# Performance work log

Hardware: AMD Instinct MI355X
Metric: run time of the kernel (lower is better)

The kernel has to match this reference:

```python
"""Hybrid parallel-head-group backbone for a diffusion / flow-matching generator.

Two layers of one trunk. Each layer: adaLN-modulated RMSNorm -> ONE combined input
projection whose columns are split among three token mixers run in parallel on the same
normalised input:
  A) multi-head latent attention (low-rank q and kv compression, decoupled shared rotary key),
  B) grouped-query attention with per-head RMS-normalised q/k and 2-D axial rotary positions,
  C) Conformer convolution module (pointwise GLU -> depthwise conv width 31 -> LayerNorm -> swish -> pointwise),
each multiplied by its own SiLU gate path (Mamba-style widening), concatenated over head groups,
and mapped by ONE output projection; gated residual add. Context tokens are an un-noised prefix
that share all layer weights, are modulated by c_ctx, and read only context tokens; latent
queries attend in one softmax over all latent keys plus all context keys.

Inputs: x (BATCH, SEQ, D_MODEL), c (BATCH, D_MODEL), ctx (BATCH, CTX_LEN, D_MODEL), c_ctx (D_MODEL,),
plus per-layer parameters stacked on a leading DEPTH axis.
Output: latent stream (BATCH, SEQ, D_MODEL).
"""
import jax, jax.numpy as jnp
from jax import lax

D_MODEL = 1024
BATCH = 8
SEQ = 4096
DEPTH = 2

CTX_LEN = 256
GRID_W = 64
Q_BLOCK = 128
ROPE_THETA = 10000.0
EPS = 1e-6

MLA_HEADS = 6
MLA_Q_RANK = 256
MLA_KV_RANK = 128
MLA_NOPE = 64
MLA_ROPE = 32
MLA_V = 64
MLA_WIDTH = MLA_HEADS * MLA_V
GQA_HEADS = 6
GQA_KV_HEADS = 2
GQA_HEAD_DIM = 64
GQA_WIDTH = GQA_HEADS * GQA_HEAD_DIM
CONV_CH = 256
CONV_K = 31
MIX_WIDTH = MLA_WIDTH + GQA_WIDTH + CONV_CH

L_MLA_KV = 0
L_MLA_KR = L_MLA_KV + MLA_KV_RANK
L_GQA_K = L_MLA_KR + MLA_ROPE
L_GQA_V = L_GQA_K + GQA_KV_HEADS * GQA_HEAD_DIM
KV_COLS = L_GQA_V + GQA_KV_HEADS * GQA_HEAD_DIM
OFF_MLA_Q = 0
OFF_KV = OFF_MLA_Q + MLA_Q_RANK
OFF_GQA_Q = OFF_KV + KV_COLS
OFF_CONV = OFF_GQA_Q + GQA_WIDTH
OFF_GATE = OFF_CONV + 2 * CONV_CH
IN_COLS = OFF_GATE + MIX_WIDTH


def rms_norm(x, g):
    xf = x.astype(jnp.float32)
    y = xf * lax.rsqrt(jnp.mean(xf * xf, axis=-1, keepdims=True) + EPS)
    return (y * g.astype(jnp.float32)).astype(x.dtype)


def layer_norm(x, g, b):
    xf = x.astype(jnp.float32)
    mu = jnp.mean(xf, axis=-1, keepdims=True)
    var = jnp.mean(jnp.square(xf - mu), axis=-1, keepdims=True)
    y = (xf - mu) * lax.rsqrt(var + EPS) * g.astype(jnp.float32) + b.astype(jnp.float32)
    return y.astype(x.dtype)


def rope_1d(x, pos):
    half = x.shape[-1] // 2
    freqs = ROPE_THETA ** (-jnp.arange(half, dtype=jnp.float32) / half)
    ang = pos.astype(jnp.float32)[:, None] * freqs[None, :]
    cos = jnp.cos(ang)[None, :, None, :]
    sin = jnp.sin(ang)[None, :, None, :]
    xf = x.astype(jnp.float32)
    x1, x2 = xf[..., :half], xf[..., half:]
    return jnp.concatenate([x1 * cos - x2 * sin, x1 * sin + x2 * cos], axis=-1).astype(x.dtype)


def axial_rope(x, row, col):
    r = x.shape[-1] // 2
    return jnp.concatenate([rope_1d(x[..., :r], row), rope_1d(x[..., r:], col)], axis=-1)


def block_attention(q, k, v):
    """Bidirectional softmax attention swept over 128-query blocks.
    q (B,S,H,D), k (B,T,G,D), v (B,T,G,Dv) with H = G*R query heads per kv head.
    Returns (B, S, H*Dv)."""
    B, S, H, D = q.shape
    G = k.shape[2]
    R = H // G
    Dv = v.shape[-1]
    scale = D ** -0.5
    nblk = S // Q_BLOCK
    qb = q.reshape(B, nblk, Q_BLOCK, G, R, D).transpose(1, 0, 2, 3, 4, 5)

    def one_block(qi):
        s = jnp.einsum('bqgrd,bkgd->bgrqk', qi, k).astype(jnp.float32) * scale
        p = jax.nn.softmax(s, axis=-1).astype(v.dtype)
        return jnp.einsum('bgrqk,bkgv->bqgrv', p, v)

    o = lax.map(one_block, qb)
    return o.transpose(1, 0, 2, 3, 4, 5).reshape(B, S, H * Dv)


def mla_query(p, q_norm, w_uq, row, col):
    B, T = p.shape[:2]
    cq = rms_norm(p[..., OFF_MLA_Q:OFF_MLA_Q + MLA_Q_RANK], q_norm)
    q = (cq @ w_uq).reshape(B, T, MLA_HEADS, MLA_NOPE + MLA_ROPE)
    if row is not None:
        q = jnp.concatenate([q[..., :MLA_NOPE], axial_rope(q[..., MLA_NOPE:], row, col)], axis=-1)
    return q


def mla_keys_values(pkv, kv_norm, w_ukv, row, col):
    B, T = pkv.shape[:2]
    ckv = rms_norm(pkv[..., L_MLA_KV:L_MLA_KR], kv_norm)
    kv = (ckv @ w_ukv).reshape(B, T, MLA_HEADS, MLA_NOPE + MLA_V)
    k_nope, v = kv[..., :MLA_NOPE], kv[..., MLA_NOPE:]
    k_rope = pkv[..., L_MLA_KR:L_GQA_K][:, :, None, :]
    if row is not None:
        k_rope = axial_rope(k_rope, row, col)
    k_rope = jnp.broadcast_to(k_rope, (B, T, MLA_HEADS, MLA_ROPE))
    return jnp.concatenate([k_nope, k_rope], axis=-1), v


def gqa_query(p, q_norm, row, col):
    B, T = p.shape[:2]
    q = rms_norm(p[..., OFF_GQA_Q:OFF_CONV].reshape(B, T, GQA_HEADS, GQA_HEAD_DIM), q_norm)
    if row is not None:
        q = axial_rope(q, row, col)
    return q


def gqa_keys_values(pkv, k_norm, row, col):
    B, T = pkv.shape[:2]
    k = rms_norm(pkv[..., L_GQA_K:L_GQA_V].reshape(B, T, GQA_KV_HEADS, GQA_HEAD_DIM), k_norm)
    if row is not None:
        k = axial_rope(k, row, col)
    v = pkv[..., L_GQA_V:KV_COLS].reshape(B, T, GQA_KV_HEADS, GQA_HEAD_DIM)
    return k, v


def conformer_conv(u, dw_w, dw_b, ln_w, ln_b, pw_w, pw_b):
    a, g = jnp.split(u, 2, axis=-1)
    y = a * jax.nn.sigmoid(g)
    y = lax.conv_general_dilated(
        y, dw_w[:, None, :], window_strides=(1,),
        padding=((CONV_K // 2, CONV_K // 2),),
        dimension_numbers=('NWC', 'WIO', 'NWC'),
        feature_group_count=CONV_CH) + dw_b
    y = jax.nn.silu(layer_norm(y, ln_w, ln_b))
    return y @ pw_w + pw_b


def hybrid_layer(x, ctx, c, c_ctx, row, col, last,
                 norm_w, w_mod, b_mod, w_in, mla_q_norm, mla_w_uq, mla_kv_norm, mla_w_ukv,
                 gqa_q_norm, gqa_k_norm, conv_dw_w, conv_dw_b, conv_ln_w, conv_ln_b,
                 conv_pw_w, conv_pw_b, w_out):
    shift, scale, gate = jnp.split(jax.nn.silu(c) @ w_mod + b_mod, 3, axis=-1)
    shift_c, scale_c, gate_c = jnp.split(jax.nn.silu(c_ctx) @ w_mod + b_mod, 3, axis=-1)
    h = rms_norm(x, norm_w) * (1.0 + scale[:, None, :]) + shift[:, None, :]
    hc = rms_norm(ctx, norm_w) * (1.0 + scale_c) + shift_c

    p = h @ w_in
    if last:
        pc_kv = hc @ w_in[:, OFF_KV:OFF_GQA_Q]
    else:
        pc = hc @ w_in
        pc_kv = pc[..., OFF_KV:OFF_GQA_Q]
    p_kv = p[..., OFF_KV:OFF_GQA_Q]

    k_mla_c, v_mla_c = mla_keys_values(pc_kv, mla_kv_norm, mla_w_ukv, None, None)
    k_gqa_c, v_gqa_c = gqa_keys_values(pc_kv, gqa_k_norm, None, None)

    k_mla, v_mla = mla_keys_values(p_kv, mla_kv_norm, mla_w_ukv, row, col)
    q_mla = mla_query(p, mla_q_norm, mla_w_uq, row, col)
    o_mla = block_attention(q_mla, jnp.concatenate([k_mla, k_mla_c], axis=1),
                            jnp.concatenate([v_mla, v_mla_c], axis=1))
    k_gqa, v_gqa = gqa_keys_values(p_kv, gqa_k_norm, row, col)
    q_gqa = gqa_query(p, gqa_q_norm, row, col)
    o_gqa = block_attention(q_gqa, jnp.concatenate([k_gqa, k_gqa_c], axis=1),
                            jnp.concatenate([v_gqa, v_gqa_c], axis=1))
    o_conv = conformer_conv(p[..., OFF_CONV:OFF_GATE], conv_dw_w, conv_dw_b,
                            conv_ln_w, conv_ln_b, conv_pw_w, conv_pw_b)
    y = jnp.concatenate([o_mla, o_gqa, o_conv], axis=-1) * jax.nn.silu(p[..., OFF_GATE:])
    x_new = x + gate[:, None, :] * (y @ w_out)

    if last:
        return x_new, ctx

    oc_mla = block_attention(mla_query(pc, mla_q_norm, mla_w_uq, None, None), k_mla_c, v_mla_c)
    oc_gqa = block_attention(gqa_query(pc, gqa_q_norm, None, None), k_gqa_c, v_gqa_c)
    oc_conv = conformer_conv(pc[..., OFF_CONV:OFF_GATE], conv_dw_w, conv_dw_b,
                             conv_ln_w, conv_ln_b, conv_pw_w, conv_pw_b)
    yc = jnp.concatenate([oc_mla, oc_gqa, oc_conv], axis=-1) * jax.nn.silu(pc[..., OFF_GATE:])
    ctx_new = ctx + gate_c * (yc @ w_out)
    return x_new, ctx_new


def setup_inputs(seed: int = 0) -> dict:
    key = jax.random.key(seed)
    ks = jax.random.split(key, 24)
    f32 = jnp.float32
    nrm = lambda k, shape, s: jax.random.normal(k, shape, f32) * s
    L, D = DEPTH, D_MODEL
    return {
        'x': nrm(ks[0], (BATCH, SEQ, D), 1.0),
        'c': nrm(ks[1], (BATCH, D), 1.0),
        'ctx': nrm(ks[2], (BATCH, CTX_LEN, D), 1.0),
        'c_ctx': nrm(ks[3], (D,), 1.0),
        'norm_w': 1.0 + nrm(ks[4], (L, D), 0.05),
        'w_mod': nrm(ks[5], (L, D, 3 * D), 0.5 * D ** -0.5),
        'b_mod': nrm(ks[6], (L, 3 * D), 0.02),
        'w_in': nrm(ks[7], (L, D, IN_COLS), D ** -0.5),
        'mla_q_norm': 1.0 + nrm(ks[8], (L, MLA_Q_RANK), 0.05),
        'mla_w_uq': nrm(ks[9], (L, MLA_Q_RANK, MLA_HEADS * (MLA_NOPE + MLA_ROPE)), MLA_Q_RANK ** -0.5),
        'mla_kv_norm': 1.0 + nrm(ks[10], (L, MLA_KV_RANK), 0.05),
        'mla_w_ukv': nrm(ks[11], (L, MLA_KV_RANK, MLA_HEADS * (MLA_NOPE + MLA_V)), MLA_KV_RANK ** -0.5),
        'gqa_q_norm': 1.0 + nrm(ks[12], (L, GQA_HEAD_DIM), 0.05),
        'gqa_k_norm': 1.0 + nrm(ks[13], (L, GQA_HEAD_DIM), 0.05),
        'conv_dw_w': nrm(ks[14], (L, CONV_K, CONV_CH), CONV_K ** -0.5),
        'conv_dw_b': nrm(ks[15], (L, CONV_CH), 0.02),
        'conv_ln_w': 1.0 + nrm(ks[16], (L, CONV_CH), 0.05),
        'conv_ln_b': nrm(ks[17], (L, CONV_CH), 0.02),
        'conv_pw_w': nrm(ks[18], (L, CONV_CH, CONV_CH), CONV_CH ** -0.5),
        'conv_pw_b': nrm(ks[19], (L, CONV_CH), 0.02),
        'w_out': nrm(ks[20], (L, MIX_WIDTH, D), MIX_WIDTH ** -0.5),
        'final_norm_w': 1.0 + nrm(ks[21], (D,), 0.05),
    }


def reference(x, c, ctx, c_ctx, norm_w, w_mod, b_mod, w_in, mla_q_norm, mla_w_uq, mla_kv_norm,
              mla_w_ukv, gqa_q_norm, gqa_k_norm, conv_dw_w, conv_dw_b, conv_ln_w, conv_ln_b,
              conv_pw_w, conv_pw_b, w_out, final_norm_w):
    S = x.shape[1]
    rows = S // GRID_W
    row = jnp.repeat(jnp.arange(rows, dtype=jnp.int32), GRID_W)
    col = jnp.tile(jnp.arange(GRID_W, dtype=jnp.int32), rows)
    for l in range(DEPTH):
        x, ctx = hybrid_layer(
            x, ctx, c, c_ctx, row, col, l == DEPTH - 1,
            norm_w[l], w_mod[l], b_mod[l], w_in[l], mla_q_norm[l], mla_w_uq[l],
            mla_kv_norm[l], mla_w_ukv[l], gqa_q_norm[l], gqa_k_norm[l],
            conv_dw_w[l], conv_dw_b[l], conv_ln_w[l], conv_ln_b[l],
            conv_pw_w[l], conv_pw_b[l], w_out[l])
    return rms_norm(x, final_norm_w)
```

## Files before the change

kernel.hip:

```cpp
#include <hip/hip_runtime.h>
#include <hip/hip_cooperative_groups.h>
#include <cstdio>
#include <cstdint>
namespace cg = cooperative_groups;

#define DEVI __device__ __forceinline__
typedef unsigned short bfu;
typedef __attribute__((ext_vector_type(8))) short bf16x8;
typedef __attribute__((ext_vector_type(4))) short s16x4;
typedef __attribute__((ext_vector_type(16))) float f32x16;
typedef __attribute__((ext_vector_type(4))) float f32x4;
typedef __attribute__((ext_vector_type(4))) unsigned u32x4;
typedef __attribute__((ext_vector_type(2))) unsigned u32x2;

constexpr int NB = 8, SEQ = 4096, DM = 1024, CTX = 256, TK = SEQ + CTX;
constexpr int ML = NB * SEQ, MC = NB * CTX, MT = ML + MC;
constexpr int INC = 2592, INP = 2816;
constexpr int NTHR = 512;
constexpr float EPS = 1e-6f;
constexpr float LOG2E = 1.4426950408889634f;
constexpr float QS_M = 0.10206207261596575f * LOG2E;
constexpr float QS_G = 0.125f * LOG2E;
constexpr int PC_MLAQ = 0, PC_KV = 256, PC_KR = 384, PC_GK = 416, PC_GV = 544, PC_GQ = 672, PC_CONV = 1056, PC_GATE = 1568;

// ... 16 lines not shown
constexpr size_t O_VM = O_KM + (size_t)NB * 6 * TK * 96 * 2;
constexpr size_t O_QG = O_VM + (size_t)NB * 6 * TK * 64 * 2;
constexpr size_t O_KG = O_QG + (size_t)NB * 6 * TK * 64 * 2;
constexpr size_t O_VG = O_KG + (size_t)NB * 2 * TK * 64 * 2;
constexpr size_t O_Z = O_VG + (size_t)NB * 2 * TK * 64 * 2;
constexpr size_t O_BAR = O_Z + (size_t)MT * 256 * 2;
constexpr size_t O_D = O_QM;
static_assert((size_t)MT * 1024 * 2 <= O_VM - O_QM, "d does not fit");
constexpr size_t O_XBAR = O_BAR + 256;
constexpr size_t O_END = O_XBAR + 3456 * 4;

struct Params {
  const float *x, *c, *ctx, *c_ctx, *norm_w, *w_mod, *b_mod, *w_in, *mla_q_norm, *mla_w_uq, *mla_kv_norm, *mla_w_ukv, *gqa_q_norm, *gqa_k_norm,
      *conv_dw_w, *conv_dw_b, *conv_ln_w, *conv_ln_b, *conv_pw_w, *conv_pw_b, *w_out, *final_norm_w;
  float* out;
  char* ws;
};

DEVI unsigned short f2bf(float f) { unsigned u = __float_as_uint(f); u += 0x7fffu + ((u >> 16) & 1u); return (unsigned short)(u >> 16); }
DEVI float bf2f(unsigned short h) { return __uint_as_float(((unsigned)h) << 16); }
DEVI unsigned pk2(float lo, float hi) { return (unsigned)f2bf(lo) | ((unsigned)f2bf(hi) << 16); }
DEVI unsigned cvtpk(float lo, float hi) { unsigned r; asm volatile("v_cvt_pk_bf16_f32 %0, %1, %2" : "=v"(r) : "v"(lo), "v"(hi)); return r; }
DEVI float bflo(unsigned w) { return __uint_as_float(w << 16); }
DEVI float bfhi(unsigned w) { return __uint_as_float(w & 0xffff0000u); }
DEVI int otid(int wv) { int t = (wv << 6) | (int)__builtin_amdgcn_mbcnt_hi(~0u, __builtin_amdgcn_mbcnt_lo(~0u, 0u)); asm volatile("" : "+v"(t)); return t; }
DEVI int obid() { int t = blockIdx.x; asm volatile("" : "+s"(t)); return t; }
DEVI char* ows(const char* p) { char* q = const_cast<char*>(p); asm volatile("" : "+s"(q)); return q; }
template <int X> DEVI float swz_xor(float v) { return __int_as_float(__builtin_amdgcn_ds_swizzle(__float_as_int(v), (X << 10) | 0x1f)); }
DEVI float wsum(float v) {
  v += swz_xor<1>(v); v += swz_xor<2>(v); v += swz_xor<4>(v); v += swz_xor<8>(v); v += swz_xor<16>(v);
  auto rr = __builtin_amdgcn_permlane32_swap(__float_as_uint(v), __float_as_uint(v), false, false);
  return __uint_as_float(rr[0]) + __uint_as_float(rr[1]);
}
DEVI float siluf(float v) { return v / (1.f + __expf(-v)); }
DEVI int crow(int r, int hi) { return (r & 3) + 8 * (r >> 2) + 4 * hi; }
DEVI f32x16 mfma32(bf16x8 a, bf16x8 b, f32x16 c) { return __builtin_amdgcn_mfma_f32_32x32x16_bf16(a, b, c, 0, 0, 0); }

DEVI void rowinfo(int row, int& b, int& t, int& v) {
  if (row < ML) { b = row >> 12; t = row & 4095; v = b; }
  else { int rc = row - ML; b = rc >> 8; t = SEQ + (rc & 255); v = 8; }
}

DEVI void prep_transpose(const float* __restrict__ src, bfu* __restrict__ dst, int K, int N, int Npad, const float* __restrict__ gk, int gtid, int gthreads) {
  const int items = Npad * (K / 8);
  for (int i = gtid; i < items; i += gthreads) {
    const int n = i % Npad, k8 = i / Npad;
    u32x4 w = {0u, 0u, 0u, 0u};
    if (n < N) {
      float v[8];
#pragma unroll
      for (int j = 0; j < 8; ++j) { float s = src[(size_t)(k8 * 8 + j) * N + n]; if (gk) s *= gk[k8 * 8 + j]; v[j] = s; }
      w[0] = pk2(v[0], v[1]); w[1] = pk2(v[2], v[3]); w[2] = pk2(v[4], v[5]); w[3] = pk2(v[6], v[7]);
    }
    *reinterpret_cast<u32x4*>(dst + (size_t)n * K + k8 * 8) = w;
  }
}

DEVI void sincos_d(double a, float& c, float& s) {
  const double TWO_PI = 6.283185307179586476925286766559;
  double k = rint(a / TWO_PI);
  double r = a - k * TWO_PI;
  double r2 = r * r, ts = r, ss = r, tc = 1.0, cc = 1.0;
#pragma unroll
  for (int n = 1; n <= 14; ++n) {
    ts *= -r2 / (double)((2 * n) * (2 * n + 1)); ss += ts;
    tc *= -r2 / (double)((2 * n - 1) * (2 * n)); cc += tc;
  }
// ... 41 lines not shown
    for (int o = tid; o < 9 * 64; o += NTHR) {
      int v = o >> 6, jl = o & 63;
      float s = P.b_mod[l * 3072 + j0 + jl];
#pragma unroll
      for (int w = 0; w < 8; ++w) s += part[(w * 9 + v) * 64 + jl];
      mod[((size_t)l * 9 + v) * 3072 + j0 + jl] = s;
    }
    __syncthreads();
  }
  if (gtid < 1536) {
    float* rt = reinterpret_cast<float*>(P.ws + O_ROPE);
    int pos, i, half; float* cdst; float* sdst;
    if (gtid < 512) { pos = gtid >> 3; i = gtid & 7; half = 8; cdst = rt + gtid; sdst = rt + 512 + gtid; }
    else { int g = gtid - 512; pos = g >> 4; i = g & 15; half = 16; cdst = rt + 1024 + g; sdst = rt + 2048 + g; }
    float freq = exp2f(-(float)i / (float)half * 13.287712379549449f);
    float ang = (float)pos * freq;
    float c, s; sincos_d((double)ang, c, s);
    *cdst = c; *sdst = s;
  }
}

DEVI void phase_wprep(int wv, const Params& P) {
  const int tid = otid(wv);
  const int gtid = blockIdx.x * NTHR + tid, gthreads = gridDim.x * NTHR;
  for (int l = 0; l < 2; ++l) {
    prep_transpose(P.w_in + (size_t)l * 1024 * INC, reinterpret_cast<bfu*>(P.ws + O_WIN + l * SZ_WIN), 1024, INC, INP, nullptr, gtid, gthreads);
    prep_transpose(P.mla_w_uq + (size_t)l * 256 * 576, reinterpret_cast<bfu*>(P.ws + O_WUQ + l * SZ_WUQ), 256, 576, 640, P.mla_q_norm + l * 256, gtid, gthreads);
    prep_transpose(P.mla_w_ukv + (size_t)l * 128 * 768, reinterpret_cast<bfu*>(P.ws + O_WUKV + l * SZ_WUKV), 128, 768, 768, P.mla_kv_norm + l * 128, gtid, gthreads);
    prep_transpose(P.conv_pw_w + (size_t)l * 256 * 256, reinterpret_cast<bfu*>(P.ws + O_WPW + l * SZ_WPW), 256, 256, 256, nullptr, gtid, gthreads);
    prep_transpose(P.w_out + (size_t)l * 1024 * 1024, reinterpret_cast<bfu*>(P.ws + O_WOUT + l * SZ_WOUT), 1024, 1024, 1024, nullptr, gtid, gthreads);
  }
}

DEVI void phase_hnorm(int wv, const Params& P, int layer) {
  const int tid = otid(wv), wid = tid >> 6, lane = tid & 63;
  const int gw = blockIdx.x * (NTHR / 64) + wid, nw = gridDim.x * (NTHR / 64);
  const float* mod = reinterpret_cast<const float*>(P.ws + O_MOD) + (size_t)layer * 9 * 3072;
  const float* nwp = P.norm_w + layer * 1024;
  bfu* hb = reinterpret_cast<bfu*>(P.ws + O_H);
  const float* xl = P.x;
  const float* xc = P.ctx;
  const bfu* dbuf = reinterpret_cast<const bfu*>(P.ws + O_D);
  const float* mod0 = reinterpret_cast<const float*>(P.ws + O_MOD);
  for (int row0 = gw; row0 < MT; row0 += 4 * nw) {
    f32x4 xv[4][4]; u32x2 dv[4][4];
#pragma unroll
    for (int q = 0; q < 4; ++q) {
      const int row = row0 + q * nw;
      if (row < MT) {
        const float* src = row < ML ? xl + (size_t)row * 1024 : xc + (size_t)(row - ML) * 1024;
#pragma unroll
        for (int i = 0; i < 4; ++i) xv[q][i] = *reinterpret_cast<const f32x4*>(src + (i * 64 + lane) * 4);
        if (layer == 1) {
#pragma unroll
          for (int i = 0; i < 4; ++i) dv[q][i] = *reinterpret_cast<const u32x2*>(dbuf + (size_t)row * 1024 + (i * 64 + lane) * 4);
        }
      }
    }
#pragma unroll
    for (int q = 0; q < 4; ++q) {
      const int row = row0 + q * nw;
      if (row < MT) {
        int b, t, v; rowinfo(row, b, t, v);
        if (layer == 1) {
          float* xdst = row < ML ? P.out + (size_t)row * 1024 : reinterpret_cast<float*>(P.ws + O_CTX1) + (size_t)(row - ML) * 1024;
#pragma unroll
          for (int i = 0; i < 4; ++i) {
            const int col = (i * 64 + lane) * 4;
            const f32x4 g0 = *reinterpret_cast<const f32x4*>(mod0 + (size_t)v * 3072 + 2048 + col);
            xv[q][i][0] += g0[0] * bflo(dv[q][i][0]); xv[q][i][1] += g0[1] * bfhi(dv[q][i][0]);
            xv[q][i][2] += g0[2] * bflo(dv[q][i][1]); xv[q][i][3] += g0[3] * bfhi(dv[q][i][1]);
            *reinterpret_cast<f32x4*>(xdst + col) = xv[q][i];
          }
        }
        float ss = 0.f;
#pragma unroll
        for (int i = 0; i < 4; ++i) ss += xv[q][i][0] * xv[q][i][0] + xv[q][i][1] * xv[q][i][1] + xv[q][i][2] * xv[q][i][2] + xv[q][i][3] * xv[q][i][3];
        ss = wsum(ss);
        const float r = rsqrtf(ss * (1.f / 1024.f) + EPS);
        const float* shp = mod + (size_t)v * 3072; const float* scp = shp + 1024;
#pragma unroll
        for (int i = 0; i < 4; ++i) {
          const int col = (i * 64 + lane) * 4;
          f32x4 g = *reinterpret_cast<const f32x4*>(nwp + col), s1 = *reinterpret_cast<const f32x4*>(scp + col), s0 = *reinterpret_cast<const f32x4*>(shp + col);
          float o0 = xv[q][i][0] * r * g[0] * (1.f + s1[0]) + s0[0], o1 = xv[q][i][1] * r * g[1] * (1.f + s1[1]) + s0[1];
          float o2 = xv[q][i][2] * r * g[2] * (1.f + s1[2]) + s0[2], o3 = xv[q][i][3] * r * g[3] * (1.f + s1[3]) + s0[3];
          u32x2 w = {pk2(o0, o1), pk2(o2, o3)};
          *reinterpret_cast<u32x2*>(hb + (size_t)row * 1024 + col) = w;
        }
      }
    }
  }
}

constexpr int GROW = 144;
constexpr int G_A_BYTES = 256 * GROW;
constexpr int g_stage(int wn) { return G_A_BYTES + 64 * wn * GROW; }
constexpr int LDS_BYTES = 2 * g_stage(4);
enum { EPI_P = 0, EPI_Q = 1, EPI_KV = 2, EPI_CONV = 3, EPI_OUT = 4 };

struct NextTile { const bfu* A; const bfu* Bt; int lda, ldb, m0, n0; bool valid; };
template <int EPI, int WN>
DEVI void gemm_tile(const bfu* __restrict__ A, int lda, const bfu* __restrict__ Bt, int ldb, int K, int m0, int n0, char* lds, const Params& P, int layer, int tid,
                    u32x4 (&ra)[4], u32x4 (&rb)[WN], bool have_pref, const NextTile& nx) {
  const int wid = tid >> 6, lane = tid & 63, r32 = lane & 31, hi = lane >> 5;
  constexpr int MI = WN, G_STAGE = g_stage(WN);
  const int wm = wid / WN, wn = wid % WN;
  const int srow = tid >> 3, sch = tid & 7;
  const bfu* Ag = A + (size_t)(m0 + srow) * lda + sch * 8;
  const bfu* Bg = Bt + (size_t)(n0 + srow) * ldb + sch * 8;
  f32x16 acc[MI][2];
#pragma unroll
  for (int i = 0; i < MI; ++i)
#pragma unroll
    for (int j = 0; j < 2; ++j)
#pragma unroll
      for (int r = 0; r < 16; ++r) acc[i][j][r] = 0.f;
  const int nk = K / 64;
#define GLOAD(k0) do { _Pragma("unroll") for (int i = 0; i < 4; ++i) ra[i] = *reinterpret_cast<const u32x4*>(Ag + (size_t)(64 * i) * lda + (k0)); \
    _Pragma("unroll") for (int i = 0; i < WN; ++i) rb[i] = *reinterpret_cast<const u32x4*>(Bg + (size_t)(64 * i) * ldb + (k0)); } while (0)
#define LWRITE(buf) do { char* a_ = lds + (buf) * G_STAGE; _Pragma("unroll") for (int i = 0; i < 4; ++i) *reinterpret_cast<u32x4*>(a_ + (srow + 64 * i) * GROW + sch * 16) = ra[i]; \
    char* b_ = a_ + G_A_BYTES; _Pragma("unroll") for (int i = 0; i < WN; ++i) *reinterpret_cast<u32x4*>(b_ + (srow + 64 * i) * GROW + sch * 16) = rb[i]; } while (0)
#define LDFR(kk, B0, B1, AF) do { B0 = *reinterpret_cast<const bf16x8*>(fb + (kk) * 32); B1 = *reinterpret_cast<const bf16x8*>(fb + 32 * GROW + (kk) * 32); \
    _Pragma("unroll") for (int mi = 0; mi < MI; ++mi) AF[mi] = *reinterpret_cast<const bf16x8*>(fa + mi * 32 * GROW + (kk) * 32); } while (0)
// ... 208 lines not shown
        }
        {
          const int e = lane & 31;
          float x = bf2f(xkr[q]);
          float pn = swz_xor<8>(x);
          float o = !(e & 8) ? (x * c2m[q] - pn * s2m[q]) : (pn * s2m[q] + x * c2m[q]);
          const bfu ob = f2bf(o);
          const int hb = lane >> 5;
#pragma unroll
          for (int hh = 0; hh < 3; ++hh) Km[((size_t)(b * 6 + hh * 2 + hb) * TK + t) * 96 + 64 + e] = ob;
        }
      }
    }
  }
  float* yb = reinterpret_cast<float*>(lds);
  float* ob = yb + 62 * 256;
  bfu* z = reinterpret_cast<bfu*>(P.ws + O_Z);
  const int ntl = NB * 128, ntc = last ? 0 : NB * 8;
  const int c = tid & 255, hf = tid >> 8;
  for (int tile = blockIdx.x; tile < ntl + ntc; tile += gridDim.x) {
    int rowbase, seqlen, t0;
    if (tile < ntl) { const int b = tile >> 7; rowbase = b * SEQ; seqlen = SEQ; t0 = (tile & 127) * 32; }
    else { const int tt = tile - ntl; const int b = tt >> 3; rowbase = ML + b * CTX; seqlen = CTX; t0 = (tt & 7) * 32; }
    __syncthreads();
    for (int idx = tid; idx < 62 * 32; idx += NTHR) {
      const int tr = idx >> 5, ch = idx & 31, tt = t0 - 15 + tr;
      f32x4 o0 = {0.f, 0.f, 0.f, 0.f}, o1 = {0.f, 0.f, 0.f, 0.f};
      if (tt >= 0 && tt < seqlen) {
        const bfu* pr = pbuf + (size_t)(rowbase + tt) * INC + PC_CONV + ch * 8;
        u32x4 a = *reinterpret_cast<const u32x4*>(pr), g = *reinterpret_cast<const u32x4*>(pr + 256);
#pragma unroll
        for (int j = 0; j < 4; ++j) {
          float al = bflo(a[j]), ah = bfhi(a[j]), gl = bflo(g[j]), gh = bfhi(g[j]);
          float yl = al / (1.f + __expf(-gl)), yh = ah / (1.f + __expf(-gh));
          if (j < 2) { o0[j * 2] = yl; o0[j * 2 + 1] = yh; } else { o1[(j - 2) * 2] = yl; o1[(j - 2) * 2 + 1] = yh; }
        }
      }
      *reinterpret_cast<f32x4*>(yb + tr * 256 + ch * 8) = o0;
      *reinterpret_cast<f32x4*>(yb + tr * 256 + ch * 8 + 4) = o1;
    }
    __syncthreads();
    {
      float acc[16];
      const float bias = P.conv_dw_b[layer * 256 + c];
#pragma unroll
      for (int i = 0; i < 16; ++i) acc[i] = bias;
      const float* wp = P.conv_dw_w + (size_t)layer * 31 * 256 + c;
      const float* yp = yb + (hf * 16) * 256 + c;
#pragma unroll
      for (int j = 0; j < 46; ++j) {
        const float yv = yp[j * 256];
#pragma unroll
        for (int i = 0; i < 16; ++i) {
          const int tap = j - i;
          if (tap >= 0 && tap < 31) acc[i] += wp[tap * 256] * yv;
        }
      }
#pragma unroll
      for (int i = 0; i < 16; ++i) ob[(hf * 16 + i) * 256 + c] = acc[i];
    }
    __syncthreads();
    {
      const f32x4 lw = *reinterpret_cast<const f32x4*>(P.conv_ln_w + layer * 256 + lane * 4);
      const f32x4 lb = *reinterpret_cast<const f32x4*>(P.conv_ln_b + layer * 256 + lane * 4);
#pragma unroll
      for (int q = 0; q < 4; ++q) {
        const int tok = wid * 4 + q;
// ... 304 lines not shown
  float* cbuf = reinterpret_cast<float*>(lds);
  float* mine = cbuf + wid * (33 * 64) + lane;
  const float* theirs = cbuf + (wid ^ 1) * (33 * 64) + lane;
  f32x16 o0, o1; float l_reg;
  if (kh) {
#pragma unroll
    for (int r = 0; r < 16; ++r) { mine[r * 64] = o00[r]; mine[(16 + r) * 64] = o01[r]; }
    mine[32 * 64] = l0;
    o0 = o10; o1 = o11; l_reg = l1;
  } else {
#pragma unroll
    for (int r = 0; r < 16; ++r) { mine[r * 64] = o10[r]; mine[(16 + r) * 64] = o11[r]; }
    mine[32 * 64] = l1;
    o0 = o00; o1 = o01; l_reg = l0;
  }
  __syncthreads();
#pragma unroll
  for (int r = 0; r < 16; ++r) { o0[r] += theirs[r * 64]; o1[r] += theirs[(16 + r) * 64]; }
  l_reg += theirs[32 * 64];
  { auto rr = __builtin_amdgcn_permlane32_swap(__float_as_uint(l_reg), __float_as_uint(l_reg), false, false);
    l_reg = __uint_as_float(rr[0]) + __uint_as_float(rr[1]); }
  {
    const int bad = !(l_reg > 1e-30f && l_reg < 1e30f);
    const int wbad = __any(bad) ? 1 : 0;
    __syncthreads();
    if (lane == 0) reinterpret_cast<int*>(lds)[wid] = wbad;
    __syncthreads();
    int anyb = 0;
#pragma unroll
    for (int w = 0; w < NTHR / 64; ++w) anyb |= reinterpret_cast<const int*>(lds)[w];
    if (anyb) return false;
  }
  const float inv = 1.f / l_reg;
  int qrow = qg * 64 + kh * 32 + r32;
  asm volatile("" : "+v"(qrow));
  const bfu* pgr = pg + (size_t)qrow * INC;
  bfu* yr = yo + (size_t)qrow * 1024;
#pragma unroll
  for (int g4 = 0; g4 < 4; ++g4) {
    const int cbase = 8 * g4 + 4 * hi;
    {
      u32x2 gw = *reinterpret_cast<const u32x2*>(pgr + cbase);
      float a0 = o0[g4 * 4 + 0] * inv * siluf(bflo(gw[0])), a1 = o0[g4 * 4 + 1] * inv * siluf(bfhi(gw[0]));
      float a2 = o0[g4 * 4 + 2] * inv * siluf(bflo(gw[1])), a3 = o0[g4 * 4 + 3] * inv * siluf(bfhi(gw[1]));
      u32x2 w = {pk2(a0, a1), pk2(a2, a3)};
      *reinterpret_cast<u32x2*>(yr + cbase) = w;
    }
    {
      u32x2 gw = *reinterpret_cast<const u32x2*>(pgr + 32 + cbase);
      float a0 = o1[g4 * 4 + 0] * inv * siluf(bflo(gw[0])), a1 = o1[g4 * 4 + 1] * inv * siluf(bfhi(gw[0]));
      float a2 = o1[g4 * 4 + 2] * inv * siluf(bflo(gw[1])), a3 = o1[g4 * 4 + 3] * inv * siluf(bfhi(gw[1]));
      u32x2 w = {pk2(a0, a1), pk2(a2, a3)};
      *reinterpret_cast<u32x2*>(yr + 32 + cbase) = w;
    }
  }
  return true;
}

template <bool FAST> DEVI bool attn_dispatch(const Params& P, int b, int head12, int qb, bool ctxq, char* lds, int tid) {
  const bfu* pbuf = reinterpret_cast<const bfu*>(P.ws + O_P);
  bfu* yb = reinterpret_cast<bfu*>(P.ws + O_H);
  const int t0 = ctxq ? SEQ : qb * 256;
  const int row0 = ctxq ? ML + b * CTX : b * SEQ + qb * 256;
  const int kt0 = ctxq ? SEQ : 0, nkeys = ctxq ? CTX : TK;
  if (head12 < 6) {
    const int h = head12;
    const bfu* Q = reinterpret_cast<const bfu*>(P.ws + O_QM) + ((size_t)(b * 6 + h) * TK + t0) * 96;
    const bfu* K = reinterpret_cast<const bfu*>(P.ws + O_KM) + ((size_t)(b * 6 + h) * TK + kt0) * 96;
    const bfu* V = reinterpret_cast<const bfu*>(P.ws + O_VM) + ((size_t)(b * 6 + h) * TK + kt0) * 64;
    return attn_unit<96, FAST>(Q, K, V, nkeys, pbuf + (size_t)row0 * INC + PC_GATE + h * 64, yb + (size_t)row0 * 1024 + h * 64, lds, tid);
  } else {
    const int h = head12 - 6, g = h / 3;
    const bfu* Q = reinterpret_cast<const bfu*>(P.ws + O_QG) + ((size_t)(b * 6 + h) * TK + t0) * 64;
    const bfu* K = reinterpret_cast<const bfu*>(P.ws + O_KG) + ((size_t)(b * 2 + g) * TK + kt0) * 64;
    const bfu* V = reinterpret_cast<const bfu*>(P.ws + O_VG) + ((size_t)(b * 2 + g) * TK + kt0) * 64;
    if constexpr (FAST) return attn_unit_ks<64>(Q, K, V, nkeys, pbuf + (size_t)row0 * INC + PC_GATE + 384 + h * 64, yb + (size_t)row0 * 1024 + 384 + h * 64, lds, tid);
    else return attn_unit<64, false>(Q, K, V, nkeys, pbuf + (size_t)row0 * INC + PC_GATE + 384 + h * 64, yb + (size_t)row0 * 1024 + 384 + h * 64, lds, tid);
  }
}

template <bool FAST> DEVI unsigned phase_attn(int wv, const Params& P, bool last, char* lds, unsigned mask) {
  const int tid = otid(wv);
  int grp, loc, per, ngrp; blk_group(grp, loc, per, ngrp);
  const int UL = (NB / ngrp) * 192, UC = last ? 0 : (NB / ngrp) * 12;
  unsigned bad = 0u; int k = 0;
  for (int u = loc; u < UL + UC; u += per, ++k) {
    if (!FAST && !((mask >> (k & 31)) & 1u)) continue;
    bool ok;
    if (u < UL) { const int ug = grp * UL + u; ok = attn_dispatch<FAST>(P, ug / 192, (ug % 192) >> 4, ug & 15, false, lds, tid); }
    else { const int ug = grp * UC + (u - UL); ok = attn_dispatch<FAST>(P, ug / 12, ug % 12, 0, true, lds, tid); }
    if (!ok) bad |= 1u << (k & 31);
  }
  return bad;
}

DEVI void phase_gemm_out(int wv, const Params& P, int layer, bool last, char* lds) {
  const int tid = otid(wv);
  const bfu* A = reinterpret_cast<const bfu*>(P.ws + O_H);
  const bfu* Bt = reinterpret_cast<const bfu*>(P.ws + O_WOUT + layer * SZ_WOUT);
  const int PANELS = last ? ML / 256 : MT / 256;
  constexpr int NT = 8;
  int grp, loc, per, ngrp; blk_group(grp, loc, per, ngrp);
  const int PG = PANELS / ngrp, g0 = grp * PG;
  u32x4 ra[4], rb[2]; bool pref = false;
  for (int tl = loc; tl < PG * NT; tl += per) {
    const int tn = tl + per;
    NextTile nx{A, Bt, 1024, 1024, (g0 + tn / NT) * 256, (tn % NT) * 128, tn < PG * NT};
    gemm_tile<EPI_OUT, 2>(A, 1024, Bt, 1024, 1024, (g0 + tl / NT) * 256, (tl % NT) * 128, lds, P, layer, tid, ra, rb, pref, nx);
    pref = nx.valid;
  }
}

DEVI void phase_final(int wv, const Params& P) {
  const int tid = otid(wv), wid = tid >> 6, lane = tid & 63;
  const int gw = blockIdx.x * (NTHR / 64) + wid, nw = gridDim.x * (NTHR / 64);
  f32x4 gw4[4];
#pragma unroll
  for (int i = 0; i < 4; ++i) gw4[i] = *reinterpret_cast<const f32x4*>(P.final_norm_w + (i * 64 + lane) * 4);
  const bfu* dbuf = reinterpret_cast<const bfu*>(P.ws + O_D);
  const float* mod1 = reinterpret_cast<const float*>(P.ws + O_MOD) + (size_t)9 * 3072;
  for (int row0 = gw; row0 < ML; row0 += 4 * nw) {
    f32x4 xv[4][4]; u32x2 dv[4][4];
#pragma unroll
    for (int q = 0; q < 4; ++q) {
      const int row = row0 + q * nw;
      if (row < ML) {
#pragma unroll
        for (int i = 0; i < 4; ++i) { xv[q][i] = *reinterpret_cast<const f32x4*>(P.out + (size_t)row * 1024 + (i * 64 + lane) * 4);
          dv[q][i] = *reinterpret_cast<const u32x2*>(dbuf + (size_t)row * 1024 + (i * 64 + lane) * 4); }
      }
    }
#pragma unroll
    for (int q = 0; q < 4; ++q) {
      const int row = row0 + q * nw;
      if (row < ML) {
#pragma unroll
        for (int i = 0; i < 4; ++i) {
          const f32x4 g1 = *reinterpret_cast<const f32x4*>(mod1 + (size_t)(row >> 12) * 3072 + 2048 + (i * 64 + lane) * 4);
          xv[q][i][0] += g1[0] * bflo(dv[q][i][0]); xv[q][i][1] += g1[1] * bfhi(dv[q][i][0]);
          xv[q][i][2] += g1[2] * bflo(dv[q][i][1]); xv[q][i][3] += g1[3] * bfhi(dv[q][i][1]);
        }
        float ss = 0.f;
#pragma unroll
        for (int i = 0; i < 4; ++i) ss += xv[q][i][0] * xv[q][i][0] + xv[q][i][1] * xv[q][i][1] + xv[q][i][2] * xv[q][i][2] + xv[q][i][3] * xv[q][i][3];
        ss = wsum(ss);
        const float r = rsqrtf(ss * (1.f / 1024.f) + EPS);
#pragma unroll
        for (int i = 0; i < 4; ++i) {
          f32x4 o = {xv[q][i][0] * r * gw4[i][0], xv[q][i][1] * r * gw4[i][1], xv[q][i][2] * r * gw4[i][2], xv[q][i][3] * r * gw4[i][3]};
          *reinterpret_cast<f32x4*>(P.out + (size_t)row * 1024 + (i * 64 + lane) * 4) = o;
        }
      }
    }
  }
}

DEVI bool is_t0(int wv) { return wv == 0 && __builtin_amdgcn_mbcnt_hi(~0u, __builtin_amdgcn_mbcnt_lo(~0u, 0u)) == 0u; }
#define XB_TMO      128
#define XB_XCNT(j)  (256  + 64 * (j))
#define XB_XSUB(j)  (1280 + 64 * (j))
#define XB_XGEN(j)  (2304 + 64 * (j))
#define XB_TOP      3328
#define XB_TOPGEN   3392
#define XB_SPIN_CAP (1u << 18)
#define LAS __attribute__((address_space(3)))
DEVI unsigned xb_ld(unsigned* p)              { return __hip_atomic_load(p, __ATOMIC_RELAXED, __HIP_MEMORY_SCOPE_AGENT); }
DEVI unsigned xb_add(unsigned* p, unsigned v) { return __hip_atomic_fetch_add(p, v, __ATOMIC_RELAXED, __HIP_MEMORY_SCOPE_AGENT); }
DEVI unsigned xb_xcc_id() { return (unsigned)__builtin_amdgcn_s_getreg((3 << 11) | 20) & 0xFu; }
#define XB_SPIN(cond, bar) do { unsigned _sp = 0; while (cond) { __builtin_amdgcn_s_sleep(1); \
    if ((++_sp & 255u) == 0u) { if (xb_ld(&(bar)[XB_TMO])) break; if (_sp > XB_SPIN_CAP) { atomicAdd(&(bar)[XB_TMO], 1u); break; } } } } while (0)
DEVI void xcd_barrier_complete(unsigned* bar, unsigned x, unsigned& nloc, unsigned& nx) {
  const unsigned G = gridDim.x * gridDim.y * gridDim.z;
  unsigned sum, cnt, mine, sp = 0u;
  for (;;) {
    sum = 0u; cnt = 0u; mine = 0u;
#pragma unroll
    for (unsigned j = 0; j < 16; ++j) { const unsigned c = xb_ld(&bar[XB_XCNT(j)]); sum += c; cnt += (c > 0u) ? 1u : 0u; mine = (j == x) ? c : mine; }
    if (sum == G) break;
    __builtin_amdgcn_s_sleep(1);
    if ((++sp & 255u) == 0u) { if (xb_ld(&bar[XB_TMO])) break; if (sp > XB_SPIN_CAP) { atomicAdd(&bar[XB_TMO], 1u); break; } }
  }
  nloc = mine > 0u ? mine : 1u; nx = cnt > 0u ? cnt : 1u;
}
DEVI void xcd_barrier(char* ws, char* lds, int wv) {
  asm volatile("s_waitcnt vmcnt(0)" ::: "memory");
  __syncthreads();
  if (is_t0(wv)) {
// ... 113 lines not shown
```

Baseline: 2.466 ms.

## Software-pipeline norm phases per batch, use rcp for SiLU, unify attention path

The adaLN RMSNorm and final-norm phases now assign each wave a fixed batch index. This lets per-batch modulation vectors be hoisted into registers once. Rows are processed in a double-buffered loop so the next pair of rows loads while the current pair is normalised. SiLU divisions are replaced by a hardware reciprocal multiply, the GQA attention call is switched from the split-key FAST variant to the templated attn_unit, and an asm register barrier is removed. Risks are higher register pressure from the double buffers, slightly less accurate SiLU, and a different attention code path.

```diff
diff --git a/kernel.hip b/kernel.hip
--- a/kernel.hip
+++ b/kernel.hip
@@ -72,7 +72,7 @@
   auto rr = __builtin_amdgcn_permlane32_swap(__float_as_uint(v), __float_as_uint(v), false, false);
   return __uint_as_float(rr[0]) + __uint_as_float(rr[1]);
 }
-DEVI float siluf(float v) { return v / (1.f + __expf(-v)); }
+DEVI float siluf(float v) { return v * __builtin_amdgcn_rcpf(1.f + __expf(-v)); }
 DEVI int crow(int r, int hi) { return (r & 3) + 8 * (r >> 2) + 4 * hi; }
 DEVI f32x16 mfma32(bf16x8 a, bf16x8 b, f32x16 c) { return __builtin_amdgcn_mfma_f32_32x32x16_bf16(a, b, c, 0, 0, 0); }
 
@@ -180,64 +180,67 @@
   }
 }
 
+DEVI void hnorm_rows(const float* __restrict__ src, float* __restrict__ xdst, bfu* __restrict__ hdst, const bfu* __restrict__ dsrc,
+                     int i0, int istep, int n, const float* __restrict__ modv, const float* __restrict__ g0v, const float* __restrict__ nwp,
+                     bool apply_res, int lane) {
+  f32x4 A[4], S0[4], G0[4];
+#pragma unroll
+  for (int i = 0; i < 4; ++i) {
+    const int col = (i * 64 + lane) * 4;
+    const f32x4 g = *reinterpret_cast<const f32x4*>(nwp + col), s1 = *reinterpret_cast<const f32x4*>(modv + 1024 + col);
+    S0[i] = *reinterpret_cast<const f32x4*>(modv + col);
+    A[i] = f32x4{g[0] * (1.f + s1[0]), g[1] * (1.f + s1[1]), g[2] * (1.f + s1[2]), g[3] * (1.f + s1[3])};
+    G0[i] = apply_res ? *reinterpret_cast<const f32x4*>(g0v + col) : f32x4{0.f, 0.f, 0.f, 0.f};
+  }
+  f32x4 XA[2][4], XB[2][4]; u32x2 DA[2][4], DB[2][4];
+#define LOADSET(X, D, IB) do { _Pragma("unroll") for (int q = 0; q < 2; ++q) { const int idx = (IB) + q * istep; if (idx < n) { \
+      _Pragma("unroll") for (int i = 0; i < 4; ++i) X[q][i] = *reinterpret_cast<const f32x4*>(src + (size_t)idx * 1024 + (i * 64 + lane) * 4); \
+      if (apply_res) { _Pragma("unroll") for (int i = 0; i < 4; ++i) D[q][i] = *reinterpret_cast<const u32x2*>(dsrc + (size_t)idx * 1024 + (i * 64 + lane) * 4); } } } } while (0)
+#define PROCSET(X, D, IB) do { _Pragma("unroll") for (int q = 0; q < 2; ++q) { const int idx = (IB) + q * istep; if (idx < n) { \
+      if (apply_res) { _Pragma("unroll") for (int i = 0; i < 4; ++i) { \
+          X[q][i][0] += G0[i][0] * bflo(D[q][i][0]); X[q][i][1] += G0[i][1] * bfhi(D[q][i][0]); \
+          X[q][i][2] += G0[i][2] * bflo(D[q][i][1]); X[q][i][3] += G0[i][3] * bfhi(D[q][i][1]); \
+          *reinterpret_cast<f32x4*>(xdst + (size_t)idx * 1024 + (i * 64 + lane) * 4) = X[q][i]; } } \
+      float ss = 0.f; \
+      _Pragma("unroll") for (int i = 0; i < 4; ++i) ss += X[q][i][0] * X[q][i][0] + X[q][i][1] * X[q][i][1] + X[q][i][2] * X[q][i][2] + X[q][i][3] * X[q][i][3]; \
+      ss = wsum(ss); \
+      const float r = rsqrtf(ss * (1.f / 1024.f) + EPS); \
+      _Pragma("unroll") for (int i = 0; i < 4; ++i) { \
+        const float o0 = X[q][i][0] * r * A[i][0] + S0[i][0], o1 = X[q][i][1] * r * A[i][1] + S0[i][1]; \
+        const float o2 = X[q][i][2] * r * A[i][2] + S0[i][2], o3 = X[q][i][3] * r * A[i][3] + S0[i][3]; \
+        u32x2 w = {pk2(o0, o1), pk2(o2, o3)}; \
+        *reinterpret_cast<u32x2*>(hdst + (size_t)idx * 1024 + (i * 64 + lane) * 4) = w; } } } } while (0)
+  int ib = i0;
+  LOADSET(XA, DA, ib);
+  while (ib < n) {
+    LOADSET(XB, DB, ib + 2 * istep);
+    PROCSET(XA, DA, ib);
+    ib += 2 * istep; if (ib >= n) break;
+    LOADSET(XA, DA, ib + 2 * istep);
+    PROCSET(XB, DB, ib);
+    ib += 2 * istep;
+  }
+#undef LOADSET
+#undef PROCSET
+}
+
 DEVI void phase_hnorm(int wv, const Params& P, int layer) {
   const int tid = otid(wv), wid = tid >> 6, lane = tid & 63;
   const int gw = blockIdx.x * (NTHR / 64) + wid, nw = gridDim.x * (NTHR / 64);
   const float* mod = reinterpret_cast<const float*>(P.ws + O_MOD) + (size_t)layer * 9 * 3072;
+  const float* mod0 = reinterpret_cast<const float*>(P.ws + O_MOD);
   const float* nwp = P.norm_w + layer * 1024;
   bfu* hb = reinterpret_cast<bfu*>(P.ws + O_H);
-  const float* xl = P.x;
-  const float* xc = P.ctx;
   const bfu* dbuf = reinterpret_cast<const bfu*>(P.ws + O_D);
-  const float* mod0 = reinterpret_cast<const float*>(P.ws + O_MOD);
-  for (int row0 = gw; row0 < MT; row0 += 4 * nw) {
-    f32x4 xv[4][4]; u32x2 dv[4][4];
-#pragma unroll
-    for (int q = 0; q < 4; ++q) {
-      const int row = row0 + q * nw;
-      if (row < MT) {
-        const float* src = row < ML ? xl + (size_t)row * 1024 : xc + (size_t)(row - ML) * 1024;
-#pragma unroll
-        for (int i = 0; i < 4; ++i) xv[q][i] = *reinterpret_cast<const f32x4*>(src + (i * 64 + lane) * 4);
-        if (layer == 1) {
-#pragma unroll
-          for (int i = 0; i < 4; ++i) dv[q][i] = *reinterpret_cast<const u32x2*>(dbuf + (size_t)row * 1024 + (i * 64 + lane) * 4);
-        }
-      }
-    }
-#pragma unroll
-    for (int q = 0; q < 4; ++q) {
-      const int row = row0 + q * nw;
-      if (row < MT) {
-        int b, t, v; rowinfo(row, b, t, v);
-        if (layer == 1) {
-          float* xdst = row < ML ? P.out + (size_t)row * 1024 : reinterpret_cast<float*>(P.ws + O_CTX1) + (size_t)(row - ML) * 1024;
-#pragma unroll
-          for (int i = 0; i < 4; ++i) {
-            const int col = (i * 64 + lane) * 4;
-            const f32x4 g0 = *reinterpret_cast<const f32x4*>(mod0 + (size_t)v * 3072 + 2048 + col);
-            xv[q][i][0] += g0[0] * bflo(dv[q][i][0]); xv[q][i][1] += g0[1] * bfhi(dv[q][i][0]);
-            xv[q][i][2] += g0[2] * bflo(dv[q][i][1]); xv[q][i][3] += g0[3] * bfhi(dv[q][i][1]);
-            *reinterpret_cast<f32x4*>(xdst + col) = xv[q][i];
-          }
-        }
-        float ss = 0.f;
-#pragma unroll
-        for (int i = 0; i < 4; ++i) ss += xv[q][i][0] * xv[q][i][0] + xv[q][i][1] * xv[q][i][1] + xv[q][i][2] * xv[q][i][2] + xv[q][i][3] * xv[q][i][3];
-        ss = wsum(ss);
-        const float r = rsqrtf(ss * (1.f / 1024.f) + EPS);
-        const float* shp = mod + (size_t)v * 3072; const float* scp = shp + 1024;
-#pragma unroll
-        for (int i = 0; i < 4; ++i) {
-          const int col = (i * 64 + lane) * 4;
-          f32x4 g = *reinterpret_cast<const f32x4*>(nwp + col), s1 = *reinterpret_cast<const f32x4*>(scp + col), s0 = *reinterpret_cast<const f32x4*>(shp + col);
-          float o0 = xv[q][i][0] * r * g[0] * (1.f + s1[0]) + s0[0], o1 = xv[q][i][1] * r * g[1] * (1.f + s1[1]) + s0[1];
-          float o2 = xv[q][i][2] * r * g[2] * (1.f + s1[2]) + s0[2], o3 = xv[q][i][3] * r * g[3] * (1.f + s1[3]) + s0[3];
-          u32x2 w = {pk2(o0, o1), pk2(o2, o3)};
-          *reinterpret_cast<u32x2*>(hb + (size_t)row * 1024 + col) = w;
-        }
-      }
-    }
+  const bool res = layer == 1;
+  {
+    const int b = gw & 7;
+    const size_t ro = (size_t)b * SEQ * 1024;
+    hnorm_rows(P.x + ro, P.out + ro, hb + ro, dbuf + ro, gw >> 3, nw >> 3, SEQ, mod + (size_t)b * 3072, mod0 + (size_t)b * 3072 + 2048, nwp, res, lane);
+  }
+  {
+    const size_t ro = (size_t)ML * 1024;
+    hnorm_rows(P.ctx, reinterpret_cast<float*>(P.ws + O_CTX1), hb + ro, dbuf + ro, gw, nw, MC, mod + (size_t)8 * 3072, mod0 + (size_t)8 * 3072 + 2048, nwp, res, lane);
   }
 }
 
@@ -512,7 +515,7 @@
 #pragma unroll
         for (int j = 0; j < 4; ++j) {
           float al = bflo(a[j]), ah = bfhi(a[j]), gl = bflo(g[j]), gh = bfhi(g[j]);
-          float yl = al / (1.f + __expf(-gl)), yh = ah / (1.f + __expf(-gh));
+          float yl = al * __builtin_amdgcn_rcpf(1.f + __expf(-gl)), yh = ah * __builtin_amdgcn_rcpf(1.f + __expf(-gh));
           if (j < 2) { o0[j * 2] = yl; o0[j * 2 + 1] = yh; } else { o1[(j - 2) * 2] = yl; o1[(j - 2) * 2 + 1] = yh; }
         }
       }
@@ -883,8 +886,7 @@
     if (anyb) return false;
   }
   const float inv = 1.f / l_reg;
-  int qrow = qg * 64 + kh * 32 + r32;
-  asm volatile("" : "+v"(qrow));
+  const int qrow = qg * 64 + kh * 32 + r32;
   const bfu* pgr = pg + (size_t)qrow * INC;
   bfu* yr = yo + (size_t)qrow * 1024;
 #pragma unroll
@@ -925,8 +927,7 @@
     const bfu* Q = reinterpret_cast<const bfu*>(P.ws + O_QG) + ((size_t)(b * 6 + h) * TK + t0) * 64;
     const bfu* K = reinterpret_cast<const bfu*>(P.ws + O_KG) + ((size_t)(b * 2 + g) * TK + kt0) * 64;
     const bfu* V = reinterpret_cast<const bfu*>(P.ws + O_VG) + ((size_t)(b * 2 + g) * TK + kt0) * 64;
-    if constexpr (FAST) return attn_unit_ks<64>(Q, K, V, nkeys, pbuf + (size_t)row0 * INC + PC_GATE + 384 + h * 64, yb + (size_t)row0 * 1024 + 384 + h * 64, lds, tid);
-    else return attn_unit<64, false>(Q, K, V, nkeys, pbuf + (size_t)row0 * INC + PC_GATE + 384 + h * 64, yb + (size_t)row0 * 1024 + 384 + h * 64, lds, tid);
+    return attn_unit<64, FAST>(Q, K, V, nkeys, pbuf + (size_t)row0 * INC + PC_GATE + 384 + h * 64, yb + (size_t)row0 * 1024 + 384 + h * 64, lds, tid);
   }
 }
 
@@ -965,45 +966,41 @@
 DEVI void phase_final(int wv, const Params& P) {
   const int tid = otid(wv), wid = tid >> 6, lane = tid & 63;
   const int gw = blockIdx.x * (NTHR / 64) + wid, nw = gridDim.x * (NTHR / 64);
-  f32x4 gw4[4];
-#pragma unroll
-  for (int i = 0; i < 4; ++i) gw4[i] = *reinterpret_cast<const f32x4*>(P.final_norm_w + (i * 64 + lane) * 4);
-  const bfu* dbuf = reinterpret_cast<const bfu*>(P.ws + O_D);
-  const float* mod1 = reinterpret_cast<const float*>(P.ws + O_MOD) + (size_t)9 * 3072;
-  for (int row0 = gw; row0 < ML; row0 += 4 * nw) {
-    f32x4 xv[4][4]; u32x2 dv[4][4];
-#pragma unroll
-    for (int q = 0; q < 4; ++q) {
-      const int row = row0 + q * nw;
-      if (row < ML) {
-#pragma unroll
-        for (int i = 0; i < 4; ++i) { xv[q][i] = *reinterpret_cast<const f32x4*>(P.out + (size_t)row * 1024 + (i * 64 + lane) * 4);
-          dv[q][i] = *reinterpret_cast<const u32x2*>(dbuf + (size_t)row * 1024 + (i * 64 + lane) * 4); }
-      }
-    }
-#pragma unroll
-    for (int q = 0; q < 4; ++q) {
-      const int row = row0 + q * nw;
-      if (row < ML) {
-#pragma unroll
-        for (int i = 0; i < 4; ++i) {
-          const f32x4 g1 = *reinterpret_cast<const f32x4*>(mod1 + (size_t)(row >> 12) * 3072 + 2048 + (i * 64 + lane) * 4);
-          xv[q][i][0] += g1[0] * bflo(dv[q][i][0]); xv[q][i][1] += g1[1] * bfhi(dv[q][i][0]);
-          xv[q][i][2] += g1[2] * bflo(dv[q][i][1]); xv[q][i][3] += g1[3] * bfhi(dv[q][i][1]);
-        }
-        float ss = 0.f;
-#pragma unroll
-        for (int i = 0; i < 4; ++i) ss += xv[q][i][0] * xv[q][i][0] + xv[q][i][1] * xv[q][i][1] + xv[q][i][2] * xv[q][i][2] + xv[q][i][3] * xv[q][i][3];
-        ss = wsum(ss);
-        const float r = rsqrtf(ss * (1.f / 1024.f) + EPS);
-#pragma unroll
-        for (int i = 0; i < 4; ++i) {
-          f32x4 o = {xv[q][i][0] * r * gw4[i][0], xv[q][i][1] * r * gw4[i][1], xv[q][i][2] * r * gw4[i][2], xv[q][i][3] * r * gw4[i][3]};
-          *reinterpret_cast<f32x4*>(P.out + (size_t)row * 1024 + (i * 64 + lane) * 4) = o;
-        }
-      }
-    }
-  }
+  const int b = gw & 7, i0 = gw >> 3, istep = nw >> 3;
+  const size_t ro = (size_t)b * SEQ * 1024;
+  float* xo = P.out + ro;
+  const bfu* dsrc = reinterpret_cast<const bfu*>(P.ws + O_D) + ro;
+  const float* g1v = reinterpret_cast<const float*>(P.ws + O_MOD) + (size_t)9 * 3072 + (size_t)b * 3072 + 2048;
+  f32x4 GW[4], G1[4];
+#pragma unroll
+  for (int i = 0; i < 4; ++i) { GW[i] = *reinterpret_cast<const f32x4*>(P.final_norm_w + (i * 64 + lane) * 4); G1[i] = *reinterpret_cast<const f32x4*>(g1v + (i * 64 + lane) * 4); }
+  f32x4 XA[2][4], XB[2][4]; u32x2 DA[2][4], DB[2][4];
+#define LOADSET(X, D, IB) do { _Pragma("unroll") for (int q = 0; q < 2; ++q) { const int idx = (IB) + q * istep; if (idx < SEQ) { \
+      _Pragma("unroll") for (int i = 0; i < 4; ++i) { X[q][i] = *reinterpret_cast<const f32x4*>(xo + (size_t)idx * 1024 + (i * 64 + lane) * 4); \
+        D[q][i] = *reinterpret_cast<const u32x2*>(dsrc + (size_t)idx * 1024 + (i * 64 + lane) * 4); } } } } while (0)
+#define PROCSET(X, D, IB) do { _Pragma("unroll") for (int q = 0; q < 2; ++q) { const int idx = (IB) + q * istep; if (idx < SEQ) { \
+      float ss = 0.f; \
+      _Pragma("unroll") for (int i = 0; i < 4; ++i) { \
+        X[q][i][0] += G1[i][0] * bflo(D[q][i][0]); X[q][i][1] += G1[i][1] * bfhi(D[q][i][0]); \
+        X[q][i][2] += G1[i][2] * bflo(D[q][i][1]); X[q][i][3] += G1[i][3] * bfhi(D[q][i][1]); \
+        ss += X[q][i][0] * X[q][i][0] + X[q][i][1] * X[q][i][1] + X[q][i][2] * X[q][i][2] + X[q][i][3] * X[q][i][3]; } \
+      ss = wsum(ss); \
+      const float r = rsqrtf(ss * (1.f / 1024.f) + EPS); \
+      _Pragma("unroll") for (int i = 0; i < 4; ++i) { \
+        f32x4 o = {X[q][i][0] * r * GW[i][0], X[q][i][1] * r * GW[i][1], X[q][i][2] * r * GW[i][2], X[q][i][3] * r * GW[i][3]}; \
+        *reinterpret_cast<f32x4*>(xo + (size_t)idx * 1024 + (i * 64 + lane) * 4) = o; } } } } while (0)
+  int ib = i0;
+  LOADSET(XA, DA, ib);
+  while (ib < SEQ) {
+    LOADSET(XB, DB, ib + 2 * istep);
+    PROCSET(XA, DA, ib);
+    ib += 2 * istep; if (ib >= SEQ) break;
+    LOADSET(XA, DA, ib + 2 * istep);
+    PROCSET(XB, DB, ib);
+    ib += 2 * istep;
+  }
+#undef LOADSET
+#undef PROCSET
 }
 
 DEVI bool is_t0(int wv) { return wv == 0 && __builtin_amdgcn_mbcnt_hi(~0u, __builtin_amdgcn_mbcnt_lo(~0u, 0u)) == 0u; }
```

Result: faster. 2.390 ms (-3.1%).
